# Kernel tuning notes

Hardware: AMD Instinct MI355X
Metric: run time of the kernel (lower is better)

Reference implementation:

```python
import jax, jax.numpy as jnp
from jax import lax

D_MODEL = 1024
BATCH = 8
SEQ = 2048
DEPTH = 2

CTX_LEN = 256
GRID_W = 64
N_MOD = 9
D_FF = 2816
EPS = 1e-6
A_HEADS = 4
A_HEAD_DIM = 128
A_WIDTH = A_HEADS * A_HEAD_DIM
MLSTM_CHUNK = 128
CONV_W = 3
B_GROUPS = 4
B_GROUP_DIM = 128
B_WIDTH = B_GROUPS * B_GROUP_DIM
SGU_CHUNK = 128
EVEN_IN = 4 * A_WIDTH + 4 * A_HEADS + 2 * B_WIDTH
EVEN_MIX = A_WIDTH + B_WIDTH
C_HEADS = 16
C_KV_HEADS = 4
C_GROUP = C_HEADS // C_KV_HEADS
C_HEAD_DIM = 64
WINDOW = 128
ATTN_BLOCK = 128
ODD_QKV = (C_HEADS + 2 * C_KV_HEADS) * C_HEAD_DIM
ROPE_BASE = 10000.0
N_EVEN = (DEPTH + 1) // 2
N_ODD = DEPTH // 2


f32 = jnp.float32


def _rms_norm(t):
    tf = t.astype(f32)
    return (tf * lax.rsqrt(jnp.mean(tf * tf, axis=-1, keepdims=True) + EPS)).astype(t.dtype)


def _modulation(s, w, b):
    m = s @ w + b
    return m.reshape(s.shape[0], N_MOD, 1, D_MODEL)


def _modulate(h, shift, scale):
    return _rms_norm(h) * (1.0 + scale) + shift


def _swiglu(h, w_in, w_out):
    g, u = jnp.split(h @ w_in, 2, axis=-1)
    return (jax.nn.silu(g) * u) @ w_out


def _axial_rope_tables(T):
    rows = T // GRID_W
    row, col = jnp.meshgrid(jnp.arange(rows), jnp.arange(GRID_W), indexing='ij')
    n_freq = C_HEAD_DIM // 4
    inv = ROPE_BASE ** (-jnp.arange(n_freq, dtype=f32) / n_freq)
    ang = jnp.concatenate([row.reshape(-1, 1).astype(f32) * inv,
                           col.reshape(-1, 1).astype(f32) * inv], axis=-1)
    return jnp.cos(ang), jnp.sin(ang)


def _apply_rope(t, cos, sin):
    x1, x2 = t[..., 0::2], t[..., 1::2]
    cs = cos[None, :, None, :].astype(t.dtype)
    sn = sin[None, :, None, :].astype(t.dtype)
    return jnp.stack([x1 * cs - x2 * sn, x1 * sn + x2 * cs], axis=-1).reshape(t.shape)


def _centred_depthwise_conv(x, w):
    C = x.shape[-1]
    return lax.conv_general_dilated(x, w[:, None, :].astype(x.dtype), window_strides=(1,),
                                    padding=[(CONV_W // 2, CONV_W // 2)],
                                    dimension_numbers=('NWC', 'WIO', 'NWC'),
                                    feature_group_count=C)


def _zero_state(B_):
    return (jnp.zeros((B_, A_HEADS, A_HEAD_DIM, A_HEAD_DIM), f32),
            jnp.zeros((B_, A_HEADS, A_HEAD_DIM), f32),
            jnp.zeros((B_, A_HEADS), f32))


def _mlstm_chunkwise(q, k, v, ig, lf, state):
    B_, H, T, d = q.shape
    L = MLSTM_CHUNK
    N = T // L
    q = q.reshape(B_, H, N, L, d)
    k = k.reshape(B_, H, N, L, d)
    v = v.reshape(B_, H, N, L, d)
    ig = ig.reshape(B_, H, N, L)
    b = jnp.cumsum(lf.reshape(B_, H, N, L), axis=-1)
    g = b[..., -1]
    a = g[..., None] - b + ig
    m_loc = jnp.max(a, axis=-1)
    w = jnp.exp(a - m_loc[..., None])
    C_loc = jnp.einsum('bhnl,bhnld,bhnle->bhnde', w, k, v)
    n_loc = jnp.einsum('bhnl,bhnld->bhnd', w, k)

    def step(carry, xs):
        C, n, m = carry
        g_j, m_loc_j, C_loc_j, n_loc_j = xs
        m_new = jnp.maximum(g_j + m, m_loc_j)
        dec = jnp.exp(g_j + m - m_new)
        add = jnp.exp(m_loc_j - m_new)
        C_new = dec[..., None, None] * C + add[..., None, None] * C_loc_j
        n_new = dec[..., None] * n + add[..., None] * n_loc_j
        return (C_new, n_new, m_new), (C, n, m)

    xs = (jnp.moveaxis(g, 2, 0), jnp.moveaxis(m_loc, 2, 0),
          jnp.moveaxis(C_loc, 2, 0), jnp.moveaxis(n_loc, 2, 0))
    final, (C_prev, n_prev, m_prev) = lax.scan(step, state, xs)
    C_prev = jnp.moveaxis(C_prev, 0, 2)
    n_prev = jnp.moveaxis(n_prev, 0, 2)
    m_prev = jnp.moveaxis(m_prev, 0, 2)

    e = b + m_prev[..., None]
    tril = jnp.tril(jnp.ones((L, L), dtype=bool))
    Dm = jnp.where(tril, b[..., :, None] - b[..., None, :] + ig[..., None, :], -jnp.inf)
    m_t = jnp.maximum(e, jnp.max(Dm, axis=-1))
    S = jnp.einsum('bhntd,bhnsd->bhnts', q, k) * jnp.exp(Dm - m_t[..., None])
    inter = jnp.exp(e - m_t)
    num = (jnp.einsum('bhnts,bhnse->bhnte', S, v)
           + inter[..., None] * jnp.einsum('bhntd,bhnde->bhnte', q, C_prev))
    den = jnp.sum(S, axis=-1) + inter * jnp.einsum('bhntd,bhnd->bhnt', q, n_prev)
    h = num / jnp.maximum(jnp.abs(den), jnp.exp(-m_t))[..., None]
    return h.reshape(B_, H, T, d), final


def _flip(ts):
    return tuple(jnp.flip(t, axis=2) for t in ts)


def _even_stream_inputs(n, w_in, conv_w, gate_b):
    B_, T, _ = n.shape
    p = n @ w_in
    qk, v, o, gates, uv = jnp.split(
        p, [2 * A_WIDTH, 3 * A_WIDTH, 4 * A_WIDTH, 4 * A_WIDTH + 4 * A_HEADS], axis=-1)
    q, k = jnp.split(jax.nn.silu(_centred_depthwise_conv(qk, conv_w)), 2, axis=-1)

    def heads(t):
        return t.reshape(B_, T, A_HEADS, A_HEAD_DIM).transpose(0, 2, 1, 3).astype(f32)

    q, k, v = heads(q), heads(k) * (A_HEAD_DIM ** -0.5), heads(v)
    gt = (gates.astype(f32) + gate_b.reshape(-1).astype(f32)).reshape(B_, T, 4, A_HEADS).transpose(2, 0, 3, 1)
    fwd = (gt[0], jax.nn.log_sigmoid(gt[1]))
    bwd = (gt[2], jax.nn.log_sigmoid(gt[3]))
    return (q, k, v), fwd, bwd, o, uv


def _spatial_gating(uv, norm_g, ws, sb):
    u, v = jnp.split(jax.nn.gelu(uv), 2, axis=-1)
    v = _rms_norm(v) * norm_g
    B_, T, _ = v.shape
    vb = v.reshape(B_, T // SGU_CHUNK, SGU_CHUNK, B_GROUPS, B_GROUP_DIM)
    mixed = jnp.einsum('gpq,bnqgc->bnpgc', ws, vb) + sb.T[:, :, None]
    return u * mixed.reshape(B_, T, B_WIDTH)


def _even_output(hsum, o, uv, mnorm, sgu_g, ws, sb, w_out):
    B_, H, T, d = hsum.shape
    hn = hsum * lax.rsqrt(jnp.mean(hsum * hsum, axis=-1, keepdims=True) + EPS) * mnorm[None, :, None, :].astype(f32)
    h_a = jax.nn.sigmoid(o) * hn.transpose(0, 2, 1, 3).reshape(B_, T, A_WIDTH).astype(o.dtype)
    h_b = _spatial_gating(uv, sgu_g, ws, sb)
    return jnp.concatenate([h_a, h_b], axis=-1) @ w_out


def _even_mixer(nx, nc, w_in, w_out, conv_w, gate_b, mnorm, sgu_g, ws, sb, need_ctx):
    qkv_c, fw_c, bw_c, o_c, uv_c = _even_stream_inputs(nc, w_in, conv_w, gate_b)
    qkv_x, fw_x, bw_x, o_x, uv_x = _even_stream_inputs(nx, w_in, conv_w, gate_b)
    zero = _zero_state(nx.shape[0])
    hc_f, st_f = _mlstm_chunkwise(*qkv_c, *fw_c, zero)
    hc_b, st_b = _mlstm_chunkwise(*_flip(qkv_c), *_flip(bw_c), zero)
    hx_f, _ = _mlstm_chunkwise(*qkv_x, *fw_x, st_f)
    hx_b, _ = _mlstm_chunkwise(*_flip(qkv_x), *_flip(bw_x), st_b)
    yx = _even_output(hx_f + jnp.flip(hx_b, axis=2), o_x, uv_x, mnorm, sgu_g, ws, sb, w_out)
    yc = None
    if need_ctx:
        yc = _even_output(hc_f + jnp.flip(hc_b, axis=2), o_c, uv_c, mnorm, sgu_g, ws, sb, w_out)
    return yx, yc


def _softmax_with_sink(sink, *scores):
    ref = scores[0]
    s0 = jnp.broadcast_to(sink[None, :, :, None, None].astype(f32), ref.shape[:-1] + (1,))
    p = jax.nn.softmax(jnp.concatenate([s0] + [s.astype(f32) for s in scores], axis=-1), axis=-1)
    parts = []
    off = 1
    for s in scores:
        parts.append(p[..., off:off + s.shape[-1]])
        off += s.shape[-1]
    return parts


def _window_attention(q, k, v, kc, vc, sink):
    B_, T, _, _ = q.shape
    nb = T // ATTN_BLOCK
    scale = C_HEAD_DIM ** -0.5
    qb = (q * scale).reshape(B_, nb, ATTN_BLOCK, C_KV_HEADS, C_GROUP, C_HEAD_DIM).transpose(1, 0, 2, 3, 4, 5)
    pad = ((0, 0), (ATTN_BLOCK, ATTN_BLOCK), (0, 0), (0, 0))
    kp, vp = jnp.pad(k, pad), jnp.pad(v, pad)
    offs = jnp.arange(ATTN_BLOCK)
    band_offs = jnp.arange(3 * ATTN_BLOCK) - ATTN_BLOCK

    def block(args):
        qj, j = args
        start = j * ATTN_BLOCK
        kj = lax.dynamic_slice_in_dim(kp, start, 3 * ATTN_BLOCK, axis=1)
        vj = lax.dynamic_slice_in_dim(vp, start, 3 * ATTN_BLOCK, axis=1)
        qpos = start + offs
        kpos = start + band_offs
        valid = (jnp.abs(qpos[:, None] - kpos[None, :]) <= WINDOW) & (kpos[None, :] >= 0) & (kpos[None, :] < T)
        s_band = jnp.where(valid, jnp.einsum('bqhgd,bkhd->bhgqk', qj, kj).astype(f32), -jnp.inf)
        s_ctx = jnp.einsum('bqhgd,bkhd->bhgqk', qj, kc)
        p_ctx, p_band = _softmax_with_sink(sink, s_ctx, s_band)
        return (jnp.einsum('bhgqk,bkhd->bqhgd', p_ctx.astype(vc.dtype), vc)
                + jnp.einsum('bhgqk,bkhd->bqhgd', p_band.astype(vj.dtype), vj))

    out = lax.map(block, (qb, jnp.arange(nb)))
    return out.transpose(1, 0, 2, 3, 4, 5).reshape(B_, T, C_HEADS * C_HEAD_DIM)


def _context_attention(qc, kc, vc, sink):
    B_, Tc = qc.shape[:2]
    q = (qc * (C_HEAD_DIM ** -0.5)).reshape(B_, Tc, C_KV_HEADS, C_GROUP, C_HEAD_DIM)
    (p,) = _softmax_with_sink(sink, jnp.einsum('bqhgd,bkhd->bhgqk', q, kc))
    return jnp.einsum('bhgqk,bkhd->bqhgd', p.astype(vc.dtype), vc).reshape(B_, Tc, C_HEADS * C_HEAD_DIM)


def _odd_mixer(nx, nc, w_qkv, w_out, sink, cos, sin, need_ctx):
    B_, T, _ = nx.shape
    Tc = nc.shape[1]
    qdim = C_HEADS * C_HEAD_DIM
    kvdim = C_KV_HEADS * C_HEAD_DIM
    q, k, v = jnp.split(nx @ w_qkv, [qdim, qdim + kvdim], axis=-1)
    q = _apply_rope(q.reshape(B_, T, C_HEADS, C_HEAD_DIM), cos, sin)
    k = _apply_rope(k.reshape(B_, T, C_KV_HEADS, C_HEAD_DIM), cos, sin)
    v = v.reshape(B_, T, C_KV_HEADS, C_HEAD_DIM)
    kc, vc = jnp.split(nc @ w_qkv[:, qdim:], 2, axis=-1)
    kc = kc.reshape(B_, Tc, C_KV_HEADS, C_HEAD_DIM)
    vc = vc.reshape(B_, Tc, C_KV_HEADS, C_HEAD_DIM)
    sink = sink.reshape(C_KV_HEADS, C_GROUP)
    yx = _window_attention(q, k, v, kc, vc, sink) @ w_out
    yc = None
    if need_ctx:
        qc = (nc @ w_qkv[:, :qdim]).reshape(B_, Tc, C_HEADS, C_HEAD_DIM)
        yc = _context_attention(qc, kc, vc, sink) @ w_out
    return yx, yc


def setup_inputs(seed: int = 0) -> dict:
    key = jax.random.key(seed)
    ks = jax.random.split(key, 20)
    D = D_MODEL

    def nrm(k, shape, scale):
        return jax.random.normal(k, shape, jnp.float32) * scale
# ... rest of the reference not shown
```

## Files before the change

kernel.hip:

```cpp
#include <hip/hip_runtime.h>
#include <hip/hip_cooperative_groups.h>
#include <cstdio>
#include <cstdint>
namespace cg = cooperative_groups;
namespace pg8 {
#define PG8_LAS __attribute__((address_space(3)))
typedef unsigned short bf16_t;
typedef short bf16x8 __attribute__((ext_vector_type(8)));
typedef float f32x4 __attribute__((ext_vector_type(4)));
typedef unsigned u32x4 __attribute__((ext_vector_type(4)));
constexpr int BM = 256, BK = 64, HALF = 128, HTB = HALF * BK * 2  , STAGE_BYTES = 8 * HTB, NXCD = 8, WGM = 8;

__host__ __device__ __forceinline__ int lds_byte(int r, int c) { const int st = (r >> 4) * 2 + (c >> 5), rr = r & 15, cc = c & 31, ob = rr * 64 + cc * 2; return st * 1024 + (ob ^ (((ob >> 9) & 1) << 5)); }
__host__ __device__ __forceinline__ void stage_rc(int b, int& R, int& C) { const int st = b / 1024, sb = b % 1024, swz = sb ^ (((sb >> 9) & 1) << 5); R = (st >> 1) * 16 + swz / 64; C = (st & 1) * 32 + (swz % 64) / 2; }
__host__ __device__ __forceinline__ int perm32(int rho) { const int n = rho >> 4, i = rho & 15; return 8 * (i >> 2) + 4 * n + (i & 3); }

struct Unit { int pm, pn; };
struct Gemm { const bf16_t* A; const bf16_t* Bt; int M, N, K; };

struct StaticOrder {
    int nM, nN, nwg, G, c;
    __host__ __device__ void init(int M, int N, int G_, int c_) { nM = M / BM; nN = N / BM; nwg = nM * nN; G = G_; c = c_; }
    __host__ __device__ bool next(int i, Unit& u) const {
        const long L = (long)i * G + c; if (L >= nwg) return false;
        int wgid = (int)L; { const int q = nwg / NXCD, r = nwg % NXCD, xcd = wgid % NXCD, off = wgid / NXCD; wgid = (xcd < r ? xcd * (q + 1) : r * (q + 1) + (xcd - r) * q) + off; }
        const int nig = WGM * nN, gid = wgid / nig, fm = gid * WGM, gsz = (nM - fm) < WGM ? (nM - fm) : WGM;
        u.pm = fm + ((wgid % nig) % gsz); u.pn = (wgid % nig) / gsz; return true;
    }
    __device__ __forceinline__ void a_ready(const Unit&) const {}
    __device__ __forceinline__ void done(const Unit&) const {}
};

__device__ __forceinline__ unsigned cvt_pk_bf16(float lo, float hi) { unsigned r; asm volatile("v_cvt_pk_bf16_f32 %0, %1, %2" : "=v"(r) : "v"(lo), "v"(hi)); return r; }
typedef float f32x2 __attribute__((ext_vector_type(2)));
template <class Epi, class Sched, bool ALIGN_EPI = false, bool SP2 = false>
__device__ __forceinline__ void gemm_phase(PG8_LAS unsigned char* lds, const Gemm g, const Sched& S, const Epi& E) {
    int tid_ = threadIdx.x; asm volatile("" : "+v"(tid_)); const int tid = tid_, wid = __builtin_amdgcn_readfirstlane(tid >> 6), lane = tid & 63, wr = wid >> 2, wc = wid & 3, fr = lane & 15, fq = lane >> 4;
    const int K = g.K, nt = K / BK;
    unsigned voffA[2], voffB[2];
#pragma unroll
    for (int i = 0; i < 2; ++i) { int R, C; stage_rc(tid * 16 + i * 8192, R, C); const int Rb = Epi::PERM ? ((R & ~31) + perm32(R & 31)) : R;
        voffA[i] = (unsigned)(R * K + C) * 2u; voffB[i] = (unsigned)(Rb * K + C) * 2u; }
    const size_t kstep = (size_t)(BK * 2);
    const size_t hstep = (size_t)HALF * K * 2;
    const size_t tstep = 2 * hstep;
    const unsigned ldsw = (unsigned)wid * 1024u;
    const int aoff = lds_byte(wr * 64 + fr, fq * 8), boff = lds_byte(wc * 32 + fr, fq * 8);
#define PG8_SA(b, h) (((b) * 2 + (h)) * HTB)
#define PG8_SB(b, h) ((4 + (b) * 2 + (h)) * HTB)
#define PG8_STAGE(bufoff, gbase, voff) do { _Pragma("unroll") for (int _i = 0; _i < 2; ++_i) \
        __builtin_amdgcn_global_load_lds((const unsigned*)((const char*)(gbase) + (voff)[_i]), (PG8_LAS unsigned*)(lds + (bufoff) + ldsw + _i * 8192), 16, 0, 0); } while (0)
#define PG8_LDA(dst, b, h) do { _Pragma("unroll") for (int m = 0; m < 4; ++m) _Pragma("unroll") for (int k = 0; k < 2; ++k) dst[m][k] = *(const PG8_LAS bf16x8*)(lds + PG8_SA(b, h) + aoff + m * 2048 + k * 1024); } while (0)
#define PG8_LDB(dst, b, h) do { _Pragma("unroll") for (int n = 0; n < 2; ++n) _Pragma("unroll") for (int k = 0; k < 2; ++k) dst[n][k] = *(const PG8_LAS bf16x8*)(lds + PG8_SB(b, h) + boff + n * 2048 + k * 1024); } while (0)
#define PG8_MMA(ai, bj, At, Bt) do { __builtin_amdgcn_s_setprio(1); _Pragma("unroll") for (int m = 0; m < 4; ++m) _Pragma("unroll") for (int n = 0; n < 2; ++n) _Pragma("unroll") for (int k = 0; k < 2; ++k) \
        acc[ai][bj][m][n] = __builtin_amdgcn_mfma_f32_16x16x32_bf16(Bt[n][k], At[m][k], acc[ai][bj][m][n], 0, 0, 0); __builtin_amdgcn_s_setprio(0); } while (0)
#define PG8_WAIT_V(n) asm volatile("s_waitcnt vmcnt(" #n ")" ::: "memory")
#define PG8_WAIT_L(n) asm volatile("s_waitcnt lgkmcnt(" #n ")" ::: "memory")
#define PG8_BAR __builtin_amdgcn_s_barrier()
#define PG8_SCHED __builtin_amdgcn_sched_barrier(0)
    Unit cur, nxt; int ui = 0;
    if (!S.next(0, cur)) return;
    f32x4 acc[2][2][4][2];
#pragma unroll
    for (int a = 0; a < 2; ++a)
#pragma unroll
        for (int b = 0; b < 2; ++b)
#pragma unroll
            for (int m = 0; m < 4; ++m)
#pragma unroll
                for (int n = 0; n < 2; ++n) acc[a][b][m][n] = (f32x4){0.f, 0.f, 0.f, 0.f};
    bf16x8 At[4][2], B0[2][2], B1[2][2];
    const char* cA = (const char*)g.A + (size_t)cur.pm * tstep; const char* cB = (const char*)g.Bt + (size_t)cur.pn * tstep;
    S.a_ready(cur);
    if constexpr (SP2) {
        PG8_STAGE(PG8_SB(0, 0), cB, voffB); PG8_STAGE(PG8_SB(0, 1), cB + hstep, voffB); PG8_STAGE(PG8_SA(0, 0), cA, voffA); PG8_STAGE(PG8_SA(0, 1), cA + hstep, voffA);
        if (wr == 1) PG8_BAR;
        PG8_WAIT_V(2); PG8_BAR;
        PG8_STAGE(PG8_SB(1, 0), cB + kstep, voffB); PG8_STAGE(PG8_SA(1, 0), cA + kstep, voffA); PG8_STAGE(PG8_SB(1, 1), cB + hstep + kstep, voffB);
        PG8_WAIT_V(6); PG8_BAR;
    } else {
        PG8_STAGE(PG8_SB(0, 0), cB, voffB); PG8_STAGE(PG8_SA(0, 0), cA, voffA); PG8_STAGE(PG8_SB(0, 1), cB + hstep, voffB); PG8_STAGE(PG8_SA(0, 1), cA + hstep, voffA);
        if (wr == 1) PG8_BAR;
        PG8_WAIT_V(4); PG8_BAR;
        PG8_STAGE(PG8_SB(1, 0), cB + kstep, voffB); PG8_STAGE(PG8_SA(1, 0), cA + kstep, voffA); PG8_STAGE(PG8_SB(1, 1), cB + hstep + kstep, voffB);
        PG8_WAIT_V(6); PG8_BAR;
    }
    for (;;) {
        const bool has_next = S.next(ui + 1, nxt);
        const char* nA = has_next ? (const char*)g.A + (size_t)nxt.pm * tstep : cA; const char* nB = has_next ? (const char*)g.Bt + (size_t)nxt.pn * tstep : cB;
        for (int t = 0; t < nt; t += 2) {
            const bool last = (t == nt - 2);
            const char* a1 = cA + (size_t)(t + 1) * kstep;
            const char* a2 = last ? nA : cA + (size_t)(t + 2) * kstep; const char* b2 = last ? nB : cB + (size_t)(t + 2) * kstep;
            const char* a3 = a2 + kstep; const char* b3 = b2 + kstep;
            if (last && has_next) S.a_ready(nxt);
            if constexpr (SP2) {
            PG8_LDB(B0, 0, 0); PG8_LDB(B1, 0, 1); PG8_SCHED; PG8_LDA(At, 0, 0); PG8_STAGE(PG8_SA(1, 1), a1 + hstep, voffA);
            PG8_WAIT_V(8); PG8_WAIT_L(0); PG8_BAR; PG8_MMA(0, 0, At, B0); PG8_MMA(0, 1, At, B1); PG8_BAR; PG8_SCHED;
            PG8_LDA(At, 0, 1); PG8_STAGE(PG8_SB(0, 0), b2, voffB); PG8_STAGE(PG8_SB(0, 1), b2 + hstep, voffB); PG8_STAGE(PG8_SA(0, 0), a2, voffA);
            PG8_WAIT_V(8); PG8_WAIT_L(0); PG8_BAR; PG8_MMA(1, 0, At, B0); PG8_MMA(1, 1, At, B1); PG8_BAR; PG8_SCHED;
            PG8_LDB(B0, 1, 0); PG8_LDB(B1, 1, 1); PG8_SCHED; PG8_LDA(At, 1, 0); PG8_STAGE(PG8_SA(0, 1), a2 + hstep, voffA);
            PG8_WAIT_V(8); PG8_WAIT_L(0); PG8_BAR; PG8_MMA(0, 0, At, B0); PG8_MMA(0, 1, At, B1); PG8_BAR; PG8_SCHED;
            PG8_LDA(At, 1, 1); PG8_STAGE(PG8_SB(1, 0), b3, voffB); PG8_STAGE(PG8_SB(1, 1), b3 + hstep, voffB); PG8_STAGE(PG8_SA(1, 0), a3, voffA);
            PG8_WAIT_V(8); PG8_WAIT_L(0); PG8_BAR; PG8_MMA(1, 0, At, B0); PG8_MMA(1, 1, At, B1); PG8_BAR; PG8_SCHED;
            } else {
            PG8_LDB(B0, 0, 0); PG8_SCHED; PG8_LDA(At, 0, 0); PG8_STAGE(PG8_SA(1, 1), a1 + hstep, voffA);
            PG8_WAIT_L(8); PG8_BAR; PG8_WAIT_L(0); PG8_MMA(0, 0, At, B0); PG8_BAR; PG8_SCHED;
            PG8_LDB(B1, 0, 1); PG8_STAGE(PG8_SB(0, 0), b2, voffB);
            PG8_BAR; PG8_WAIT_L(0); PG8_MMA(0, 1, At, B1); PG8_BAR;
            PG8_LDA(At, 0, 1); PG8_STAGE(PG8_SA(0, 0), a2, voffA);
            PG8_BAR; PG8_WAIT_L(0); PG8_MMA(1, 0, At, B0); PG8_BAR; PG8_SCHED;
            PG8_STAGE(PG8_SB(0, 1), b2 + hstep, voffB);
            PG8_WAIT_V(6); PG8_BAR; PG8_MMA(1, 1, At, B1); PG8_BAR;
            PG8_LDB(B0, 1, 0); PG8_SCHED; PG8_LDA(At, 1, 0); PG8_STAGE(PG8_SA(0, 1), a2 + hstep, voffA);
            PG8_WAIT_L(8); PG8_BAR; PG8_WAIT_L(0); PG8_MMA(0, 0, At, B0); PG8_BAR; PG8_SCHED;
            PG8_LDB(B1, 1, 1); PG8_STAGE(PG8_SB(1, 0), b3, voffB);
            PG8_BAR; PG8_WAIT_L(0); PG8_MMA(0, 1, At, B1); PG8_BAR;
            PG8_LDA(At, 1, 1); PG8_STAGE(PG8_SA(1, 0), a3, voffA);
            PG8_BAR; PG8_WAIT_L(0); PG8_MMA(1, 0, At, B0); PG8_BAR; PG8_SCHED;
            PG8_STAGE(PG8_SB(1, 1), b3 + hstep, voffB);
            PG8_WAIT_V(6); PG8_BAR; PG8_MMA(1, 1, At, B1); PG8_BAR;
            }
// ... 38 lines not shown

constexpr int D = 1024, NB = 8, SEQ = 2048, CTXL = 256, DFF = 2816;
constexpr int MX = NB * SEQ;
constexpr int MC = NB * CTXL;
constexpr int MT = MX + MC;
constexpr int NMOD = 9;
constexpr int NEV = 3072;
constexpr int NQKV = 1536;
constexpr float EPS = 1e-6f;
constexpr int LDS_BYTES = 147456;
constexpr int NTHREADS = 512;

constexpr size_t MiB = 1u << 20;
constexpr size_t SZ_WIN = (size_t)5632 * 1024 * 2, SZ_WOUT = (size_t)1024 * 2816 * 2;
constexpr size_t WS_WIN = 0;
constexpr size_t WS_WOUT = WS_WIN + 4 * SZ_WIN;
constexpr size_t WS_WEIN = WS_WOUT + 4 * SZ_WOUT;
constexpr size_t WS_WEOUT = WS_WEIN + (size_t)3072 * 1024 * 2;
constexpr size_t WS_WQKV = WS_WEOUT + (size_t)1024 * 1024 * 2;
constexpr size_t WS_WOOUT = WS_WQKV + (size_t)1536 * 1024 * 2;
constexpr size_t WS_MOD = WS_WOOUT + (size_t)1024 * 1024 * 2;
constexpr size_t WS_WG = WS_MOD + (size_t)2 * 9 * 9216 * 4;
constexpr size_t WS_ROPE = WS_WG + (size_t)16 * 1024 * 4;
constexpr size_t WS_GATES = WS_ROPE + 8192;
constexpr size_t WS_HC = WS_GATES + (size_t)MT * 16 * 4;
constexpr size_t WS_A0 = ((WS_HC + (size_t)MC * D * 4 + 255) / 256) * 256;
constexpr size_t WS_QC = WS_A0 + (size_t)MT * D * 2;
constexpr size_t WS_KC = WS_QC + (size_t)MT * 512 * 2;
constexpr size_t WS_KCT = WS_KC + (size_t)MT * 512 * 2;
constexpr size_t WS_A1 = WS_KCT + (size_t)576 * 128 * 128 * 2;
constexpr size_t WS_BIG = WS_A1 + (size_t)MT * D * 2;
constexpr size_t WS_CTL = WS_BIG + (size_t)MT * 3072 * 2;
constexpr size_t CTL_BYTES = 16384;
constexpr size_t WS_END = WS_CTL + CTL_BYTES;

struct Args {
    const float* x; const float* c; const float* ctx; const float* c_ctx; const float* ada_w; const float* ada_b;
    const float* ffn_w_in; const float* ffn_w_out; const float* even_w_in; const float* even_w_out;
    const float* mlstm_conv; const float* mlstm_gate_b; const float* mlstm_norm; const float* sgu_norm; const float* sgu_ws; const float* sgu_b;
    const float* odd_w_qkv; const float* odd_w_out; const float* attn_sink; const float* final_norm;
    float* out; unsigned char* ws; int ph_lo, ph_hi;
};

typedef const __attribute__((address_space(4))) Args* kargp;
__device__ __forceinline__ kargp kargs() { kargp p = (kargp)__builtin_amdgcn_kernarg_segment_ptr(); asm volatile("" : "+s"(p)); return p; }
#define KA(f) (kargs()->f)
typedef __bf16 bf16x2_t __attribute__((ext_vector_type(2)));
__device__ __forceinline__ unsigned pk2(float lo, float hi) { f32x2 v = {lo, hi}; bf16x2_t b = __builtin_convertvector(v, bf16x2_t); return __builtin_bit_cast(unsigned, b); }
__device__ __forceinline__ bf16_t f2bf(float f) { return (bf16_t)(pk2(f, 0.f) & 0xffffu); }
__device__ __forceinline__ float bf2f(bf16_t v) { return __uint_as_float(((unsigned)v) << 16); }
__device__ __forceinline__ float bflo(unsigned w) { return __uint_as_float(w << 16); }
__device__ __forceinline__ float bfhi(unsigned w) { return __uint_as_float(w & 0xffff0000u); }
__device__ __forceinline__ float silu_f(float v) { return v * __builtin_amdgcn_rcpf(1.f + __expf(-v)); }
__device__ __forceinline__ float sigmoid_f(float v) { return __builtin_amdgcn_rcpf(1.f + __expf(-v)); }
__device__ __forceinline__ float gelu_tanh(float v) {
    const float z = 0.7978845608028654f * (v + 0.044715f * v * v * v);
    const float t = 1.f - 2.f * __builtin_amdgcn_rcpf(1.f + __expf(2.f * z));
    return 0.5f * v * (1.f + t);
}
__device__ __forceinline__ float wave_sum(float v) {
#pragma unroll
    for (int o = 1; o < 64; o <<= 1) v += __shfl_xor(v, o);
    return v;
}
__device__ __forceinline__ float wave_max(float v) {
#pragma unroll
    for (int o = 1; o < 64; o <<= 1) v = fmaxf(v, __shfl_xor(v, o));
    return v;
}
__device__ __forceinline__ f32x4 mfma16(bf16x8 a, bf16x8 b, f32x4 c) { return __builtin_amdgcn_mfma_f32_16x16x32_bf16(a, b, c, 0, 0, 0); }
__device__ __forceinline__ bf16x8 ldsfrag(const LAS unsigned char* p) { return *(const LAS bf16x8*)p; }

namespace pg8 {
struct EpiSwiglu {
    static constexpr bool PERM = true, AFTER_DRAIN = false;
    bf16_t* O;
    __device__ __forceinline__ void operator()(const f32x4 (&acc)[2][2][4][2], const Unit& u, int wr, int wc, int fr, int fq) const {
        const int row0 = u.pm * BM + wr * 64 + fr, col0 = u.pn * 128 + wc * 32 + 8 * fq;
#pragma unroll
        for (int ai = 0; ai < 2; ++ai)
#pragma unroll
            for (int m = 0; m < 4; ++m) {
                bf16_t* rowp = O + (size_t)(row0 + ai * HALF + m * 16) * DFF + col0;
                const f32x4 g0 = acc[ai][0][m][0], g1 = acc[ai][0][m][1], u0 = acc[ai][1][m][0], u1 = acc[ai][1][m][1];
                u32x4 w;
                w.x = ::pk2(::silu_f(g0[0]) * u0[0], ::silu_f(g0[1]) * u0[1]); w.y = ::pk2(::silu_f(g0[2]) * u0[2], ::silu_f(g0[3]) * u0[3]);
                w.z = ::pk2(::silu_f(g1[0]) * u1[0], ::silu_f(g1[1]) * u1[1]); w.w = ::pk2(::silu_f(g1[2]) * u1[2], ::silu_f(g1[3]) * u1[3]);
                *(u32x4*)rowp = w;
            }
    }
};
struct EpiResid {
    static constexpr bool PERM = false, AFTER_DRAIN = false;
    const float* bx; const float* bc; float* ox; float* oc; const float* gate;
    float coef;
    __device__ __forceinline__ void operator()(const f32x4 (&acc)[2][2][4][2], const Unit& u, int wr, int wc, int fr, int fq) const {
        const bool isx = u.pm < 64;
        const int bi = isx ? (u.pm >> 3) : 8;
        const float* base = isx ? bx : bc - (size_t)MX * D;
        float* outp = isx ? ox : oc - (size_t)MX * D;
        const int row0 = u.pm * BM + wr * 64 + fr, col0 = u.pn * BM + wc * 32 + 4 * fq;
        const float* gp = gate + (size_t)bi * 9216 + col0;
#pragma unroll
        for (int bj = 0; bj < 2; ++bj)
#pragma unroll
            for (int n = 0; n < 2; ++n) {
                const f32x4 gv = *(const f32x4*)(gp + bj * HALF + n * 16) * coef;
#pragma unroll
                for (int ai = 0; ai < 2; ++ai)
#pragma unroll
                    for (int m = 0; m < 4; ++m) {
                        const size_t off = (size_t)(row0 + ai * HALF + m * 16) * D + col0 + bj * HALF + n * 16;
                        const f32x4 b = *(const f32x4*)(base + off);
                        *(f32x4*)(outp + off) = b + gv * acc[ai][bj][m][n];
                        if (m & 1) asm volatile("" ::: "memory");
                    }
            }
    }
};
struct EpiPlain {
    static constexpr bool PERM = true, AFTER_DRAIN = false;
    bf16_t* O; int ldc;
    __device__ __forceinline__ void operator()(const f32x4 (&acc)[2][2][4][2], const Unit& u, int wr, int wc, int fr, int fq) const {
        const int row0 = u.pm * BM + wr * 64 + fr, col0 = u.pn * BM + wc * 32 + 8 * fq;
#pragma unroll
        for (int ai = 0; ai < 2; ++ai)
#pragma unroll
            for (int m = 0; m < 4; ++m) {
                bf16_t* rowp = O + (size_t)(row0 + ai * HALF + m * 16) * ldc + col0;
#pragma unroll
                for (int bj = 0; bj < 2; ++bj) {
                    const f32x4 v0 = acc[ai][bj][m][0], v1 = acc[ai][bj][m][1];
                    u32x4 w; w.x = ::pk2(v0[0], v0[1]); w.y = ::pk2(v0[2], v0[3]); w.z = ::pk2(v1[0], v1[1]); w.w = ::pk2(v1[2], v1[3]);
                    *(u32x4*)(rowp + bj * HALF) = w;
                }
            }
    }
};
struct EpiQKV {
    static constexpr bool PERM = true, AFTER_DRAIN = false;
    bf16_t* O; const float* rope;
    __device__ __forceinline__ void operator()(const f32x4 (&acc)[2][2][4][2], const Unit& u, int wr, int wc, int fr, int fq) const {
        const int row0 = u.pm * BM + wr * 64 + fr;
        const bool isx = u.pm < 64;
#pragma unroll
        for (int bj = 0; bj < 2; ++bj) {
            const int col0 = u.pn * BM + bj * HALF + wc * 32 + 8 * fq;
// ... 76 lines not shown
        float* wg = (float*)(ws + WS_WG);
        for (int i = gt; i < 16 * 1024; i += GT) { const int g = i >> 10, k = i & 1023; wg[i] = KA(even_w_in)[(size_t)k * 3088 + 2048 + g]; }
        float* rope = (float*)(ws + WS_ROPE);
        for (int i = gt; i < 64 * 16; i += GT) { const int pos = i >> 4, f = i & 15; const float inv = powf(10000.f, -(float)f / 16.f); const float ang = (float)pos * inv; rope[2 * i] = cosf(ang); rope[2 * i + 1] = sinf(ang); }
    }
    {
        LAS float* scr = (LAS float*)(lds + wid * 16384);
        const int gw = blockIdx.x * 8 + wid, NGW = G * 8;
        constexpr int I_IN = 16 * 176, I_OUT = 44 * 32, I_EIN = 16 * 96, I_SQ = 16 * 32, I_QKV = 16 * 48;
        constexpr int NITEMS = 4 * I_IN + 4 * I_OUT + I_EIN + I_SQ + I_QKV + I_SQ;
        for (int it = gw; it < NITEMS; it += NGW) {
            int r = it;
            if (r < 4 * I_IN) { const int mi = r / I_IN; r -= mi * I_IN; const int kb = r / 176, nb = r % 176; const int n0 = nb * 32;
                const int dest = (n0 < 2816) ? ((n0 >> 7) * 256 + (n0 & 127)) : ((((n0 - 2816) >> 7) * 256) + 128 + ((n0 - 2816) & 127));
                tr_item(KA(ffn_w_in) + (size_t)mi * 1024 * 5632, 5632, kb * 64, n0, (bf16_t*)(ws + WS_WIN + mi * SZ_WIN), 1024, dest, scr, lane); continue; }
            r -= 4 * I_IN;
            if (r < 4 * I_OUT) { const int mi = r / I_OUT; r -= mi * I_OUT; const int kb = r / 32, nb = r % 32;
                tr_item(KA(ffn_w_out) + (size_t)mi * 2816 * 1024, 1024, kb * 64, nb * 32, (bf16_t*)(ws + WS_WOUT + mi * SZ_WOUT), 2816, nb * 32, scr, lane); continue; }
            r -= 4 * I_OUT;
            if (r < I_EIN) { const int kb = r / 96, nb = r % 96; const int src = nb < 64 ? nb * 32 : 2064 + (nb - 64) * 32;
                tr_item(KA(even_w_in), 3088, kb * 64, src, (bf16_t*)(ws + WS_WEIN), 1024, nb * 32, scr, lane); continue; }
            r -= I_EIN;
            if (r < I_SQ) { const int kb = r / 32, nb = r % 32; tr_item(KA(even_w_out), 1024, kb * 64, nb * 32, (bf16_t*)(ws + WS_WEOUT), 1024, nb * 32, scr, lane); continue; }
            r -= I_SQ;
            if (r < I_QKV) { const int kb = r / 48, nb = r % 48; tr_item(KA(odd_w_qkv), 1536, kb * 64, nb * 32, (bf16_t*)(ws + WS_WQKV), 1024, nb * 32, scr, lane); continue; }
            r -= I_QKV;
            { const int kb = r / 32, nb = r % 32; tr_item(KA(odd_w_out), 1024, kb * 64, nb * 32, (bf16_t*)(ws + WS_WOOUT), 1024, nb * 32, scr, lane); }
        }
    }
}

template <bool GATES>
__device__ __forceinline__ void norm_phase(LAS unsigned char* lds, const float* hx, const float* hc, bf16_t* A0, const float* modl, int shift_i, int scale_i, int nrows,
                                           const float* wg, const float* gate_b, float* gates) {
    int tid_ = threadIdx.x; asm volatile("" : "+v"(tid_)); const int tid = tid_, lane = tid & 63, wid = __builtin_amdgcn_readfirstlane(tid >> 6), G = gridDim.x;
    LAS float* wgs = (LAS float*)lds;
    if (GATES) { for (int i = tid; i < 16 * 1024 / 4; i += NTHREADS) ((LAS f32x4*)wgs)[i] = ((const f32x4*)wg)[i]; __syncthreads(); }
    for (int R = blockIdx.x * 8 + wid; R < nrows; R += G * 8) {
        const bool isx = R < MX;
        const float* src = isx ? hx + (size_t)R * D : hc + (size_t)(R - MX) * D;
        const int bi = isx ? (R >> 11) : 8;
        const float* mb = modl + (size_t)bi * 9216;
        f32x4 v[4]; float ss = 0.f;
#pragma unroll
        for (int j = 0; j < 4; ++j) { v[j] = *(const f32x4*)(src + 256 * j + 4 * lane); ss += (v[j][0] * v[j][0] + v[j][1] * v[j][1]) + (v[j][2] * v[j][2] + v[j][3] * v[j][3]); }
        const float rstd = 1.0f / sqrtf(wave_sum(ss) * (1.f / D) + EPS);
#pragma unroll
        for (int j = 0; j < 4; ++j) {
            const f32x4 sc = *(const f32x4*)(mb + scale_i * 1024 + 256 * j + 4 * lane), sh = *(const f32x4*)(mb + shift_i * 1024 + 256 * j + 4 * lane);
            v[j] = v[j] * rstd * (sc + 1.f) + sh;
            u32x2 w; w.x = pk2(v[j][0], v[j][1]); w.y = pk2(v[j][2], v[j][3]);
            *(u32x2*)(A0 + (size_t)R * D + 256 * j + 4 * lane) = w;
        }
        if (GATES) {
            float mine = 0.f;
#pragma unroll 1
            for (int g = 0; g < 16; ++g) {
                float d = 0.f;
#pragma unroll
                for (int j = 0; j < 4; ++j) { const f32x4 w = *(const LAS f32x4*)(wgs + g * 1024 + 256 * j + 4 * lane); d += (v[j][0] * w[0] + v[j][1] * w[1]) + (v[j][2] * w[2] + v[j][3] * w[3]); }
                d = wave_sum(d);
                if (lane == g) mine = d;
            }
            if (lane < 16) gates[(size_t)R * 16 + lane] = mine + gate_b[lane];
        }
    }
    if (GATES) __syncthreads();
}

__device__ __forceinline__ void qkprep_phase(LAS unsigned char* lds, const bf16_t* P, const float* convw, bf16_t* Qc, bf16_t* Kc, bf16_t* KcT) {
    int tid_ = threadIdx.x; asm volatile("" : "+v"(tid_)); const int tid = tid_;
    constexpr int LD = 136;
    LAS bf16_t* Tt = (LAS bf16_t*)lds;
    LAS float* cw = (LAS float*)(lds + 34816);
    const int seg = tid & 15;
    for (int unit = blockIdx.x; unit < 576; unit += gridDim.x) {
        const int h = unit & 3, gc = unit >> 2, n = gc % 18, b = gc / 18;
        const int sbase = n < 2 ? MX + b * CTXL : b * SEQ, T = n < 2 ? CTXL : SEQ, t0 = n < 2 ? n * 128 : (n - 2) * 128;
// ... 538 lines not shown
        const int lp = ph >= 13 ? ph - 13 : ph - 1;
        const float* modl = mod + (size_t)layer * 9 * 9216;
        int kind = K_P0, M = MT, gi = 0, ffn = 0, Kd = 1024; float coef = 1.f;
        const bf16_t* Aop = A0; const bf16_t* Wop = nullptr;
        const float* bxp = Hx; const float* bcp = Hc;
        if (ph == 0) kind = K_P0;
        else if (ph == 23) kind = K_FINAL;
        else if (lp == 0) { kind = K_NORM; gi = 0; if (layer == 0) { bxp = KA(x); bcp = KA(ctx); } }
        else if (lp == 1) { kind = K_SWIGLU; ffn = layer * 2; }
        else if (lp == 2) { kind = K_RESID; Aop = BIG; Wop = (const bf16_t*)(ws + WS_WOUT + (size_t)(layer * 2) * SZ_WOUT); Kd = 2816; gi = 2; coef = 0.5f; if (layer == 0) { bxp = KA(x); bcp = KA(ctx); } }
        else if (layer == 0) {
            if (lp == 3) { kind = K_NORMG; gi = 3; }
            else if (lp == 4) kind = K_PLAIN;
            else if (lp == 5) kind = K_PREP;
            else if (lp == 6) kind = K_MIX0;
            else if (lp == 7) kind = K_COMB;
            else if (lp == 8) { kind = K_RESID; Aop = A1; Wop = (const bf16_t*)(ws + WS_WEOUT); gi = 5; }
            else if (lp == 9) { kind = K_NORM; gi = 6; }
            else if (lp == 10) { kind = K_SWIGLU; ffn = 1; }
            else { kind = K_RESID; Aop = BIG; Wop = (const bf16_t*)(ws + WS_WOUT + SZ_WOUT); Kd = 2816; gi = 8; coef = 0.5f; }
        } else {
            if (lp == 3) { kind = K_NORM; gi = 3; }
            else if (lp == 4) kind = K_QKV;
            else if (lp == 5) kind = K_ATTN;
            else if (lp == 6) { kind = K_RESID; Aop = A1; Wop = (const bf16_t*)(ws + WS_WOOUT); gi = 5; M = MX; }
            else if (lp == 7) { kind = K_NORM; gi = 6; M = MX; }
            else if (lp == 8) { kind = K_SWIGLU; ffn = 3; M = MX; }
            else { kind = K_RESID; Aop = BIG; Wop = (const bf16_t*)(ws + WS_WOUT + 3 * SZ_WOUT); Kd = 2816; gi = 8; coef = 0.5f; M = MX; }
        }
        const int nrep = ((REP_MASK >> kind) & 1) ? 2 : 1;
        for (int rep = 0; rep < nrep; ++rep) {
        if (rep == 1) { if (kind == K_RESID) { bxp = Hx; bcp = Hc; coef = 0.f; } __syncthreads(); }
        if (kind == K_P0) { if (EN_P0) p0_phase(lds); }
        else if (kind == K_NORM) { if (EN_NORM) norm_phase<false>(lds, bxp, bcp, A0, modl, gi, gi + 1, M, nullptr, nullptr, nullptr); }
        else if (kind == K_NORMG) { if (EN_NORM) norm_phase<true>(lds, Hx, Hc, A0, modl, gi, gi + 1, M, (const float*)(ws + WS_WG), KA(mlstm_gate_b), gates); }
        else if (kind == K_SWIGLU) { if (EN_GEMM & 1) { pg8::Gemm g{A0, (const bf16_t*)(ws + WS_WIN + (size_t)ffn * SZ_WIN), M, 5632, 1024}; pg8::StaticOrder S; S.init(M, 5632, G, c); pg8::EpiSwiglu E{BIG};
            pg8::gemm_phase<pg8::EpiSwiglu, pg8::StaticOrder, true, true>(lds, g, S, E); } }
        else if (kind == K_RESID) { if (EN_GEMM & 2) { pg8::Gemm g{Aop, Wop, M, 1024, Kd}; pg8::StaticOrder S; S.init(M, 1024, G, c); pg8::EpiResid E{bxp, bcp, Hx, Hc, modl + gi * 1024, coef};
            pg8::gemm_phase<pg8::EpiResid, pg8::StaticOrder, true, true>(lds, g, S, E); } }
        else if (kind == K_PLAIN) { if (EN_GEMM & 4) { pg8::Gemm g{A0, (const bf16_t*)(ws + WS_WEIN), MT, NEV, 1024}; pg8::StaticOrder S; S.init(MT, NEV, G, c); pg8::EpiPlain E{BIG, NEV};
            pg8::gemm_phase<pg8::EpiPlain, pg8::StaticOrder, true, true>(lds, g, S, E); } }
        else if (kind == K_QKV) { if (EN_GEMM & 8) { pg8::Gemm g{A0, (const bf16_t*)(ws + WS_WQKV), MT, NQKV, 1024}; pg8::StaticOrder S; S.init(MT, NQKV, G, c); pg8::EpiQKV E{BIG, (const float*)(ws + WS_ROPE)};
            pg8::gemm_phase<pg8::EpiQKV, pg8::StaticOrder, true, true>(lds, g, S, E); } }
        else if (kind == K_PREP) { if (EN_MLSTM && EN_PREP) qkprep_phase(lds, BIG, KA(mlstm_conv), (bf16_t*)(ws + WS_QC), (bf16_t*)(ws + WS_KC), (bf16_t*)(ws + WS_KCT)); if (EN_SGU) sgu_phase(lds, BIG, KA(sgu_norm), KA(sgu_ws), KA(sgu_b), A1); }
        else if (kind == K_MIX0) { if (EN_MLSTM) mlstm_phase(lds, BIG, gates, (const bf16_t*)(ws + WS_QC), (const bf16_t*)(ws + WS_KC), (const bf16_t*)(ws + WS_KCT), Hdir); }
        else if (kind == K_COMB) { if (EN_COMB) combine_phase(Hdir, BIG, KA(mlstm_norm), A1); }
        else if (kind == K_ATTN) { if (EN_ATTN) attn_phase(lds, BIG, KA(attn_sink), A1); }
        else { if (EN_FINAL) final_phase(Hx, KA(final_norm)); }
        }
        if (ph + 1 < hi) {
            if (ph == 0 && USE_CG_FIRST) {
                __syncthreads();
                if (threadIdx.x < 64) { __builtin_amdgcn_fence(__ATOMIC_RELEASE, "agent"); asm volatile("s_waitcnt vmcnt(0)" ::: "memory"); }
                grid.sync();
                if (threadIdx.x < 64) { __builtin_amdgcn_fence(__ATOMIC_ACQUIRE, "agent"); asm volatile("s_waitcnt vmcnt(0)" ::: "memory"); }
                __syncthreads();
            } else {
                for (int srep = 0; srep < NSYNC_REP; ++srep) xcd_barrier(bar);
            }
        }
    }
}

extern "C" void kernel_launch(void* const* d_in, const int* in_sizes, int n_in, void* d_out, int out_size, void* d_ws, size_t ws_size, hipStream_t stream) {
    static int grid = 0;
    if (grid == 0) {
        if (n_in != 20 || out_size != MX * D || ws_size < WS_END) { fprintf(stderr, "kernel_launch: unexpected problem (n_in %d out %d ws %zu need %zu)\n", n_in, out_size, ws_size, (size_t)WS_END); grid = -1; return; }
        int dev = 0, cus = 0, per_cu = 0;
        hipGetDevice(&dev);
        hipDeviceGetAttribute(&cus, hipDeviceAttributeMultiprocessorCount, dev);
        hipFuncSetAttribute((const void*)fwd_kernel, hipFuncAttributeMaxDynamicSharedMemorySize, LDS_BYTES);
        hipOccupancyMaxActiveBlocksPerMultiprocessor(&per_cu, (const void*)fwd_kernel, NTHREADS, LDS_BYTES);
        if (per_cu < 1) { fprintf(stderr, "kernel_launch: occupancy query says %d blocks per CU\n", per_cu); grid = -1; return; }
        grid = cus;
    }
// ... 22 lines not shown
```

Baseline: 2.435 ms.

## Split-K the context rows of residual GEMMs to balance persistent tiles

```diff
diff --git a/kernel.hip b/kernel.hip
--- a/kernel.hip
+++ b/kernel.hip
@@ -15,17 +15,36 @@
 __host__ __device__ __forceinline__ void stage_rc(int b, int& R, int& C) { const int st = b / 1024, sb = b % 1024, swz = sb ^ (((sb >> 9) & 1) << 5); R = (st >> 1) * 16 + swz / 64; C = (st & 1) * 32 + (swz % 64) / 2; }
 __host__ __device__ __forceinline__ int perm32(int rho) { const int n = rho >> 4, i = rho & 15; return 8 * (i >> 2) + 4 * n + (i & 3); }
 
-struct Unit { int pm, pn; };
+struct Unit { int pm, pn, k0, nt; };
 struct Gemm { const bf16_t* A; const bf16_t* Bt; int M, N, K; };
 
 struct StaticOrder {
-    int nM, nN, nwg, G, c;
-    __host__ __device__ void init(int M, int N, int G_, int c_) { nM = M / BM; nN = N / BM; nwg = nM * nN; G = G_; c = c_; }
-    __host__ __device__ bool next(int i, Unit& u) const {
+    int nM, nN, nwg, G, c, ntf;
+    __host__ __device__ void init(int M, int N, int G_, int c_, int K_) { nM = M / BM; nN = N / BM; nwg = nM * nN; G = G_; c = c_; ntf = K_ / BK; }
+    __host__ __device__ __forceinline__ bool next(int i, Unit& u) const {
         const long L = (long)i * G + c; if (L >= nwg) return false;
         int wgid = (int)L; { const int q = nwg / NXCD, r = nwg % NXCD, xcd = wgid % NXCD, off = wgid / NXCD; wgid = (xcd < r ? xcd * (q + 1) : r * (q + 1) + (xcd - r) * q) + off; }
         const int nig = WGM * nN, gid = wgid / nig, fm = gid * WGM, gsz = (nM - fm) < WGM ? (nM - fm) : WGM;
-        u.pm = fm + ((wgid % nig) % gsz); u.pn = (wgid % nig) / gsz; return true;
+        u.pm = fm + ((wgid % nig) % gsz); u.pn = (wgid % nig) / gsz; u.k0 = 0; u.nt = ntf; return true;
+    }
+    __device__ __forceinline__ void a_ready(const Unit&) const {}
+    __device__ __forceinline__ void done(const Unit&) const {}
+};
+
+struct SplitCtxOrder {
+    int nN, G, c, ntf, nctx;
+    __host__ __device__ void init(int N, int G_, int c_, int K_, int nctx_) { nN = N / BM; G = G_; c = c_; ntf = K_ / BK; nctx = nctx_; }
+    __host__ __device__ __forceinline__ bool next(int i, Unit& u) const {
+        const int L = i * G + c, nwg = 64 * nN;
+        if (L >= nwg + nctx) return false;
+        int wgid = L < nwg ? L : 0; { const int q = nwg / NXCD, xcd = wgid % NXCD, off = wgid / NXCD; wgid = xcd * q + off; }
+        const int nig = WGM * nN, gid = wgid / nig, fm = gid * WGM;
+        const int pm0 = fm + ((wgid % nig) % WGM), pn0 = (wgid % nig) / WGM;
+        const int L2 = L - nwg, tt = L2 >> 1;
+        const bool ctxu = L >= nwg;
+        Unit r;
+        r.pm = ctxu ? 64 + tt / nN : pm0; r.pn = ctxu ? tt % nN : pn0; r.nt = ctxu ? ntf / 2 : ntf; r.k0 = ctxu ? (L2 & 1) * (ntf / 2) * BK : 0;
+        u = r; return true;
     }
     __device__ __forceinline__ void a_ready(const Unit&) const {}
     __device__ __forceinline__ void done(const Unit&) const {}
@@ -36,7 +55,7 @@
 template <class Epi, class Sched, bool ALIGN_EPI = false, bool SP2 = false>
 __device__ __forceinline__ void gemm_phase(PG8_LAS unsigned char* lds, const Gemm g, const Sched& S, const Epi& E) {
     int tid_ = threadIdx.x; asm volatile("" : "+v"(tid_)); const int tid = tid_, wid = __builtin_amdgcn_readfirstlane(tid >> 6), lane = tid & 63, wr = wid >> 2, wc = wid & 3, fr = lane & 15, fq = lane >> 4;
-    const int K = g.K, nt = K / BK;
+    const int K = g.K;
     unsigned voffA[2], voffB[2];
 #pragma unroll
     for (int i = 0; i < 2; ++i) { int R, C; stage_rc(tid * 16 + i * 8192, R, C); const int Rb = Epi::PERM ? ((R & ~31) + perm32(R & 31)) : R;
@@ -70,7 +89,7 @@
 #pragma unroll
                 for (int n = 0; n < 2; ++n) acc[a][b][m][n] = (f32x4){0.f, 0.f, 0.f, 0.f};
     bf16x8 At[4][2], B0[2][2], B1[2][2];
-    const char* cA = (const char*)g.A + (size_t)cur.pm * tstep; const char* cB = (const char*)g.Bt + (size_t)cur.pn * tstep;
+    const char* cA = (const char*)g.A + (size_t)cur.pm * tstep + (size_t)cur.k0 * 2; const char* cB = (const char*)g.Bt + (size_t)cur.pn * tstep + (size_t)cur.k0 * 2;
     S.a_ready(cur);
     if constexpr (SP2) {
         PG8_STAGE(PG8_SB(0, 0), cB, voffB); PG8_STAGE(PG8_SB(0, 1), cB + hstep, voffB); PG8_STAGE(PG8_SA(0, 0), cA, voffA); PG8_STAGE(PG8_SA(0, 1), cA + hstep, voffA);
@@ -87,7 +106,8 @@
     }
     for (;;) {
         const bool has_next = S.next(ui + 1, nxt);
-        const char* nA = has_next ? (const char*)g.A + (size_t)nxt.pm * tstep : cA; const char* nB = has_next ? (const char*)g.Bt + (size_t)nxt.pn * tstep : cB;
+        const char* nA = has_next ? (const char*)g.A + (size_t)nxt.pm * tstep + (size_t)nxt.k0 * 2 : cA; const char* nB = has_next ? (const char*)g.Bt + (size_t)nxt.pn * tstep + (size_t)nxt.k0 * 2 : cB;
+        const int nt = cur.nt;
         for (int t = 0; t < nt; t += 2) {
             const bool last = (t == nt - 2);
             const char* a1 = cA + (size_t)(t + 1) * kstep;
@@ -192,7 +212,8 @@
 constexpr size_t WS_BIG = WS_A1 + (size_t)MT * D * 2;
 constexpr size_t WS_CTL = WS_BIG + (size_t)MT * 3072 * 2;
 constexpr size_t CTL_BYTES = 16384;
-constexpr size_t WS_END = WS_CTL + CTL_BYTES;
+constexpr size_t WS_PC = WS_CTL + CTL_BYTES;
+constexpr size_t WS_END = WS_PC + (size_t)MC * D * 4;
 
 struct Args {
     const float* x; const float* c; const float* ctx; const float* c_ctx; const float* ada_w; const float* ada_b;
@@ -252,10 +273,10 @@
 };
 struct EpiResid {
     static constexpr bool PERM = false, AFTER_DRAIN = false;
-    const float* bx; const float* bc; float* ox; float* oc; const float* gate;
+    const float* bx; const float* bc; float* ox; float* oc; float* pc; const float* gate;
     float coef;
     __device__ __forceinline__ void operator()(const f32x4 (&acc)[2][2][4][2], const Unit& u, int wr, int wc, int fr, int fq) const {
-        const bool isx = u.pm < 64;
+        const bool isx = u.pm < 64; const bool split = u.k0 != 0;
         const int bi = isx ? (u.pm >> 3) : 8;
         const float* base = isx ? bx : bc - (size_t)MX * D;
         float* outp = isx ? ox : oc - (size_t)MX * D;
@@ -271,8 +292,13 @@
 #pragma unroll
                     for (int m = 0; m < 4; ++m) {
                         const size_t off = (size_t)(row0 + ai * HALF + m * 16) * D + col0 + bj * HALF + n * 16;
-                        const f32x4 b = *(const f32x4*)(base + off);
-                        *(f32x4*)(outp + off) = b + gv * acc[ai][bj][m][n];
+                        const f32x4 pv = gv * acc[ai][bj][m][n];
+                        if (split) {
+                            *(f32x4*)(pc + off - (size_t)MX * D) = pv;
+                        } else {
+                            const f32x4 b = *(const f32x4*)(base + off);
+                            *(f32x4*)(outp + off) = b + pv;
+                        }
                         if (m & 1) asm volatile("" ::: "memory");
                     }
             }
@@ -415,7 +441,7 @@
 
 template <bool GATES>
 __device__ __forceinline__ void norm_phase(LAS unsigned char* lds, const float* hx, const float* hc, bf16_t* A0, const float* modl, int shift_i, int scale_i, int nrows,
-                                           const float* wg, const float* gate_b, float* gates) {
+                                           const float* wg, const float* gate_b, float* gates, float* copy_c) {
     int tid_ = threadIdx.x; asm volatile("" : "+v"(tid_)); const int tid = tid_, lane = tid & 63, wid = __builtin_amdgcn_readfirstlane(tid >> 6), G = gridDim.x;
     LAS float* wgs = (LAS float*)lds;
     if (GATES) { for (int i = tid; i < 16 * 1024 / 4; i += NTHREADS) ((LAS f32x4*)wgs)[i] = ((const f32x4*)wg)[i]; __syncthreads(); }
@@ -426,7 +452,9 @@
         const float* mb = modl + (size_t)bi * 9216;
         f32x4 v[4]; float ss = 0.f;
 #pragma unroll
-        for (int j = 0; j < 4; ++j) { v[j] = *(const f32x4*)(src + 256 * j + 4 * lane); ss += (v[j][0] * v[j][0] + v[j][1] * v[j][1]) + (v[j][2] * v[j][2] + v[j][3] * v[j][3]); }
+        for (int j = 0; j < 4; ++j) { v[j] = *(const f32x4*)(src + 256 * j + 4 * lane);
+            if (copy_c && !isx) { v[j] += *(const f32x4*)(copy_c + (size_t)(R - MX) * D + 256 * j + 4 * lane); *(f32x4*)((float*)hc + (size_t)(R - MX) * D + 256 * j + 4 * lane) = v[j]; }
+            ss += (v[j][0] * v[j][0] + v[j][1] * v[j][1]) + (v[j][2] * v[j][2] + v[j][3] * v[j][3]); }
         const float rstd = 1.0f / sqrtf(wave_sum(ss) * (1.f / D) + EPS);
 #pragma unroll
         for (int j = 0; j < 4; ++j) {
@@ -1031,15 +1059,15 @@
         for (int rep = 0; rep < nrep; ++rep) {
         if (rep == 1) { if (kind == K_RESID) { bxp = Hx; bcp = Hc; coef = 0.f; } __syncthreads(); }
         if (kind == K_P0) { if (EN_P0) p0_phase(lds); }
-        else if (kind == K_NORM) { if (EN_NORM) norm_phase<false>(lds, bxp, bcp, A0, modl, gi, gi + 1, M, nullptr, nullptr, nullptr); }
-        else if (kind == K_NORMG) { if (EN_NORM) norm_phase<true>(lds, Hx, Hc, A0, modl, gi, gi + 1, M, (const float*)(ws + WS_WG), KA(mlstm_gate_b), gates); }
-        else if (kind == K_SWIGLU) { if (EN_GEMM & 1) { pg8::Gemm g{A0, (const bf16_t*)(ws + WS_WIN + (size_t)ffn * SZ_WIN), M, 5632, 1024}; pg8::StaticOrder S; S.init(M, 5632, G, c); pg8::EpiSwiglu E{BIG};
+        else if (kind == K_NORM) { if (EN_NORM) norm_phase<false>(lds, bxp, bcp, A0, modl, gi, gi + 1, M, nullptr, nullptr, nullptr, (ph > 1 && M == MT) ? (float*)(ws + WS_PC) : nullptr); }
+        else if (kind == K_NORMG) { if (EN_NORM) norm_phase<true>(lds, Hx, Hc, A0, modl, gi, gi + 1, M, (const float*)(ws + WS_WG), KA(mlstm_gate_b), gates, (float*)(ws + WS_PC)); }
+        else if (kind == K_SWIGLU) { if (EN_GEMM & 1) { pg8::Gemm g{A0, (const bf16_t*)(ws + WS_WIN + (size_t)ffn * SZ_WIN), M, 5632, 1024}; pg8::StaticOrder S; S.init(M, 5632, G, c, 1024); pg8::EpiSwiglu E{BIG};
             pg8::gemm_phase<pg8::EpiSwiglu, pg8::StaticOrder, true, true>(lds, g, S, E); } }
-        else if (kind == K_RESID) { if (EN_GEMM & 2) { pg8::Gemm g{Aop, Wop, M, 1024, Kd}; pg8::StaticOrder S; S.init(M, 1024, G, c); pg8::EpiResid E{bxp, bcp, Hx, Hc, modl + gi * 1024, coef};
-            pg8::gemm_phase<pg8::EpiResid, pg8::StaticOrder, true, true>(lds, g, S, E); } }
-        else if (kind == K_PLAIN) { if (EN_GEMM & 4) { pg8::Gemm g{A0, (const bf16_t*)(ws + WS_WEIN), MT, NEV, 1024}; pg8::StaticOrder S; S.init(MT, NEV, G, c); pg8::EpiPlain E{BIG, NEV};
+        else if (kind == K_RESID) { if (EN_GEMM & 2) { pg8::Gemm g{Aop, Wop, M, 1024, Kd}; pg8::SplitCtxOrder S; S.init(1024, G, c, Kd, M == MT ? 64 : 0); pg8::EpiResid E{bxp, bcp, Hx, Hc, (float*)(ws + WS_PC), modl + gi * 1024, coef};
+            pg8::gemm_phase<pg8::EpiResid, pg8::SplitCtxOrder, true, true>(lds, g, S, E); } }
+        else if (kind == K_PLAIN) { if (EN_GEMM & 4) { pg8::Gemm g{A0, (const bf16_t*)(ws + WS_WEIN), MT, NEV, 1024}; pg8::StaticOrder S; S.init(MT, NEV, G, c, 1024); pg8::EpiPlain E{BIG, NEV};
             pg8::gemm_phase<pg8::EpiPlain, pg8::StaticOrder, true, true>(lds, g, S, E); } }
-        else if (kind == K_QKV) { if (EN_GEMM & 8) { pg8::Gemm g{A0, (const bf16_t*)(ws + WS_WQKV), MT, NQKV, 1024}; pg8::StaticOrder S; S.init(MT, NQKV, G, c); pg8::EpiQKV E{BIG, (const float*)(ws + WS_ROPE)};
+        else if (kind == K_QKV) { if (EN_GEMM & 8) { pg8::Gemm g{A0, (const bf16_t*)(ws + WS_WQKV), MT, NQKV, 1024}; pg8::StaticOrder S; S.init(MT, NQKV, G, c, 1024); pg8::EpiQKV E{BIG, (const float*)(ws + WS_ROPE)};
             pg8::gemm_phase<pg8::EpiQKV, pg8::StaticOrder, true, true>(lds, g, S, E); } }
         else if (kind == K_PREP) { if (EN_MLSTM && EN_PREP) qkprep_phase(lds, BIG, KA(mlstm_conv), (bf16_t*)(ws + WS_QC), (bf16_t*)(ws + WS_KC), (bf16_t*)(ws + WS_KCT)); if (EN_SGU) sgu_phase(lds, BIG, KA(sgu_norm), KA(sgu_ws), KA(sgu_b), A1); }
         else if (kind == K_MIX0) { if (EN_MLSTM) mlstm_phase(lds, BIG, gates, (const bf16_t*)(ws + WS_QC), (const bf16_t*)(ws + WS_KC), (const bf16_t*)(ws + WS_KCT), Hdir); }
```

Result: no change. 2.406 ms (-1.2%).
